# Optimization experiments

Hardware: AMD Instinct MI355X
Metric: run time of the kernel (lower is better)

The kernel has to match this reference:

```python
import math
import jax, jax.numpy as jnp
from jax import lax
import numpy as np

D_MODEL = 1024
BATCH = 8
SEQ = 4096
DEPTH = 4

CTX_LEN = 256
GRID_W = 64

N_HEADS = 8
QK_NOPE_DIM = 128
QK_ROPE_DIM = 64
V_HEAD_DIM = 128
Q_LORA_RANK = 256
KV_LORA_RANK = 256
ROPE_BASE = 10000.0
Q_BLOCK = 128
MLA_SCALE = (QK_NOPE_DIM + QK_ROPE_DIM) ** -0.5
MLA_WIDTH = N_HEADS * V_HEAD_DIM

S5_WIDTH = 1024
S5_GROUP = 16
S5_GROUPS = S5_WIDTH // S5_GROUP
S5_STATE = 64
DT_MIN = 1e-3
DT_MAX = 1e-1

D_FF = 2816
FFN_RESIDUAL_WEIGHT = 0.5
N_ADA = 9
EPS = 1e-6

IN_SPLITS = (Q_LORA_RANK, KV_LORA_RANK, QK_ROPE_DIM, S5_WIDTH, D_MODEL)
IN_COLS = Q_LORA_RANK + KV_LORA_RANK + QK_ROPE_DIM + S5_WIDTH + 2 * D_MODEL


def rmsnorm(x, g):
    xf = x.astype(jnp.float32)
    y = xf * lax.rsqrt(jnp.mean(xf * xf, axis=-1, keepdims=True) + EPS)
    return (y * g.astype(jnp.float32)).astype(x.dtype)


def sublayer_in(h, g_pre, mod, s):
    return rmsnorm(h, g_pre) * (1 + mod[:, 3 * s + 1]) + mod[:, 3 * s]


def sublayer_out(h, y, g_post, mod, s, weight):
    return h + weight * mod[:, 3 * s + 2] * rmsnorm(y, g_post)


def swiglu(h, w_gate, w_up, w_down):
    return (jax.nn.silu(h @ w_gate) * (h @ w_up)) @ w_down


def axial_rope_tables(n_tokens):
    rows = n_tokens // GRID_W
    row = jnp.repeat(jnp.arange(rows, dtype=jnp.float32), GRID_W)
    col = jnp.tile(jnp.arange(GRID_W, dtype=jnp.float32), rows)
    n_freq = QK_ROPE_DIM // 4
    inv_freq = ROPE_BASE ** (-jnp.arange(n_freq, dtype=jnp.float32) / n_freq)
    ang_r = row[:, None] * inv_freq
    ang_c = col[:, None] * inv_freq
    ang = jnp.concatenate([ang_r, ang_r, ang_c, ang_c], axis=-1)
    return jnp.cos(ang), jnp.sin(ang)


def rotate_blocks(x):
    xb = x.reshape(x.shape[:-1] + (2, 2, QK_ROPE_DIM // 4))
    rot = jnp.stack([-xb[..., 1, :], xb[..., 0, :]], axis=-2)
    return rot.reshape(x.shape)


def apply_rope(x, cos, sin):
    return x * cos + rotate_blocks(x) * sin


def split_in_proj(z):
    idx = np.cumsum(IN_SPLITS).tolist()
    return jnp.split(z, idx, axis=-1)


def mla_queries(c_q, q_norm, w_uq):
    B, L = c_q.shape[:2]
    q = (rmsnorm(c_q, q_norm) @ w_uq).reshape(B, L, N_HEADS, QK_NOPE_DIM + QK_ROPE_DIM)
    return q[..., :QK_NOPE_DIM], q[..., QK_NOPE_DIM:]


def mla_keys_values(c_kv, kv_norm, w_ukv):
    B, L = c_kv.shape[:2]
    kv = (rmsnorm(c_kv, kv_norm) @ w_ukv).reshape(B, L, N_HEADS, QK_NOPE_DIM + V_HEAD_DIM)
    return kv[..., :QK_NOPE_DIM], kv[..., QK_NOPE_DIM:]


def mla_attend(q_n, q_r, k_n, k_r, v):
    s = jnp.einsum('bqhd,bkhd->bhqk', q_n, k_n) + jnp.einsum('bqhr,bkr->bhqk', q_r, k_r)
    p = jax.nn.softmax(s.astype(jnp.float32) * MLA_SCALE, axis=-1).astype(v.dtype)
    return jnp.einsum('bhqk,bkhd->bqhd', p, v)


def s5_discretise(a_re, a_im, log_dt, b_re, b_im):
    a = lax.complex(a_re.astype(jnp.float32), a_im.astype(jnp.float32))
    dt = jnp.exp(log_dt.astype(jnp.float32))[:, None]
    a_bar = jnp.exp(a * dt)
    b = lax.complex(b_re.astype(jnp.float32), b_im.astype(jnp.float32))
    b_bar = ((a_bar - 1.0) / a)[..., None] * b
    return a_bar, b_bar


def ssm_combine(e1, e2):
    a1, b1 = e1
    a2, b2 = e2
    return a1 * a2, a2 * b1 + b2


def s5_scan(u, a_bar, b_bar, reverse, init):
    L = u.shape[1]
    bu = jnp.einsum('blgc,gnc->blgn', u.astype(jnp.float32).astype(jnp.complex64), b_bar)
    if init is not None:
        first = L - 1 if reverse else 0
        bu = bu.at[:, first].add(a_bar * init)
    a = jnp.broadcast_to(a_bar, (1, L) + a_bar.shape)
    _, xs = lax.associative_scan(ssm_combine, (a, bu), reverse=reverse, axis=1)
    return xs


def s5_readout(xs, c_mat):
    return jnp.einsum('blgn,gcn->blgc', xs, c_mat).real


def s5_bidirectional(u_x, u_c, a_re, a_im, log_dt, b_re, b_im, c_re, c_im, d_skip, need_ctx_out):
    B, L, _ = u_x.shape
    Lc = u_c.shape[1]
    ux = u_x.reshape(B, L, S5_GROUPS, S5_GROUP)
    uc = u_c.reshape(B, Lc, S5_GROUPS, S5_GROUP)
    d32 = d_skip.astype(jnp.float32)
    y_x = d32 * u_x.astype(jnp.float32)
    y_c = d32 * u_c.astype(jnp.float32) if need_ctx_out else None
    for direction in range(2):
        reverse = direction == 1
        a_bar, b_bar = s5_discretise(a_re[direction], a_im[direction], log_dt[direction],
                                     b_re[direction], b_im[direction])
        c_mat = lax.complex(c_re[direction].astype(jnp.float32), c_im[direction].astype(jnp.float32))
        xs_c = s5_scan(uc, a_bar, b_bar, reverse, None)
        s_ctx = xs_c[:, 0] if reverse else xs_c[:, -1]
        xs_x = s5_scan(ux, a_bar, b_bar, reverse, s_ctx)
        y_x = y_x + s5_readout(xs_x, c_mat).reshape(B, L, S5_WIDTH)
        if need_ctx_out:
            y_c = y_c + s5_readout(xs_c, c_mat).reshape(B, Lc, S5_WIDTH)
    y_x = y_x.astype(u_x.dtype)
    if need_ctx_out:
        y_c = y_c.astype(u_c.dtype)
    return y_x, y_c


def s5_glu(y, glu_w, glu_b):
    z = jax.nn.gelu(y)
    return z * jax.nn.sigmoid(z @ glu_w + glu_b)


def token_mixer(h_x, h_c, cos, sin, need_ctx_out, w_in, q_norm, w_uq, kv_norm, w_ukv, w_o_mla,
                a_re, a_im, log_dt, b_re, b_im, c_re, c_im, d_skip, glu_w, glu_b, w_o_s5, w_out):
    B, L, _ = h_x.shape
    Lc = h_c.shape[1]
    cq_x, ckv_x, kr_x, u_x, gm_x, gs_x = split_in_proj(h_x @ w_in)
    cq_c, ckv_c, kr_c, u_c, gm_c, gs_c = split_in_proj(h_c @ w_in)

    qn_x, qr_x = mla_queries(cq_x, q_norm, w_uq)
    qr_x = apply_rope(qr_x, cos[:, None, :], sin[:, None, :])
    kr_x = apply_rope(kr_x, cos, sin)
    kn_x, v_x = mla_keys_values(ckv_x, kv_norm, w_ukv)
    kn_c, v_c = mla_keys_values(ckv_c, kv_norm, w_ukv)
    kn_all = jnp.concatenate([kn_x, kn_c], axis=1)
    kr_all = jnp.concatenate([kr_x, kr_c], axis=1)
    v_all = jnp.concatenate([v_x, v_c], axis=1)
    nb = L // Q_BLOCK

    def to_blocks(t):
        return jnp.moveaxis(t.reshape((B, nb, Q_BLOCK) + t.shape[2:]), 1, 0)

    o_x = lax.map(lambda qb: mla_attend(qb[0], qb[1], kn_all, kr_all, v_all),
                  (to_blocks(qn_x), to_blocks(qr_x)))
    o_x = jnp.moveaxis(o_x, 0, 1).reshape(B, L, MLA_WIDTH)
    y_mla_x = o_x @ w_o_mla

    s_x, s_c = s5_bidirectional(u_x, u_c, a_re, a_im, log_dt, b_re, b_im, c_re, c_im, d_skip, need_ctx_out)
    y_s5_x = s5_glu(s_x, glu_w, glu_b) @ w_o_s5

    y_x = (jax.nn.sigmoid(gm_x) * y_mla_x + jax.nn.sigmoid(gs_x) * y_s5_x) @ w_out
    if not need_ctx_out:
        return y_x, None
    qn_c, qr_c = mla_queries(cq_c, q_norm, w_uq)
    o_c = mla_attend(qn_c, qr_c, kn_c, kr_c, v_c).reshape(B, Lc, MLA_WIDTH)
    y_mla_c = o_c @ w_o_mla
    y_s5_c = s5_glu(s_c, glu_w, glu_b) @ w_o_s5
    y_c = (jax.nn.sigmoid(gm_c) * y_mla_c + jax.nn.sigmoid(gs_c) * y_s5_c) @ w_out
    return y_x, y_c


def setup_inputs(seed: int = 0) -> dict:
    key = jax.random.key(seed)
    ks = jax.random.split(key, 32)
    f32 = jnp.float32

    def nrm(k, shape, scale):
        return jax.random.normal(k, shape, f32) * scale

    def gain(k, shape):
        return 1.0 + 0.05 * jax.random.normal(k, shape, f32)

    ssm_shape = (DEPTH, 2, S5_GROUPS, S5_STATE)
    n_idx = jnp.arange(S5_STATE, dtype=f32)
    a_re = -0.5 + 0.01 * jax.random.normal(ks[14], ssm_shape, f32)
    a_im = jnp.pi * n_idx + 0.01 * jax.random.normal(ks[15], ssm_shape, f32)
    return {
        'x': nrm(ks[0], (BATCH, SEQ, D_MODEL), 1.0),
        'c': nrm(ks[1], (BATCH, D_MODEL), 1.0),
        'ctx': nrm(ks[2], (BATCH, CTX_LEN, D_MODEL), 1.0),
        'c_ctx': nrm(ks[3], (D_MODEL,), 1.0),
        'ada_w': nrm(ks[4], (DEPTH, D_MODEL, N_ADA * D_MODEL), 0.02),
        'ada_b': nrm(ks[5], (DEPTH, N_ADA * D_MODEL), 0.01),
        'norm_pre': gain(ks[6], (DEPTH, 3, D_MODEL)),
        'norm_post': gain(ks[7], (DEPTH, 3, D_MODEL)),
        'ffn_w_gate': nrm(ks[8], (DEPTH, 2, D_MODEL, D_FF), D_MODEL ** -0.5),
        'ffn_w_up': nrm(ks[9], (DEPTH, 2, D_MODEL, D_FF), D_MODEL ** -0.5),
        'ffn_w_down': nrm(ks[10], (DEPTH, 2, D_FF, D_MODEL), D_FF ** -0.5),
        'w_in': nrm(ks[11], (DEPTH, D_MODEL, IN_COLS), D_MODEL ** -0.5),
        'q_norm': gain(ks[12], (DEPTH, Q_LORA_RANK)),
        'w_uq': nrm(ks[13], (DEPTH, Q_LORA_RANK, N_HEADS * (QK_NOPE_DIM + QK_ROPE_DIM)), Q_LORA_RANK ** -0.5),
        'kv_norm': gain(ks[16], (DEPTH, KV_LORA_RANK)),
        'w_ukv': nrm(ks[17], (DEPTH, KV_LORA_RANK, N_HEADS * (QK_NOPE_DIM + V_HEAD_DIM)), KV_LORA_RANK ** -0.5),
        'w_o_mla': nrm(ks[18], (DEPTH, MLA_WIDTH, D_MODEL), MLA_WIDTH ** -0.5),
        's5_a_re': a_re,
        's5_a_im': a_im,
        's5_log_dt': jax.random.uniform(ks[19], (DEPTH, 2, S5_GROUPS), f32,
                                        minval=math.log(DT_MIN), maxval=math.log(DT_MAX)),
        's5_b_re': nrm(ks[20], (DEPTH, 2, S5_GROUPS, S5_STATE, S5_GROUP), (2 * S5_GROUP) ** -0.5),
        's5_b_im': nrm(ks[21], (DEPTH, 2, S5_GROUPS, S5_STATE, S5_GROUP), (2 * S5_GROUP) ** -0.5),
        's5_c_re': nrm(ks[22], (DEPTH, 2, S5_GROUPS, S5_GROUP, S5_STATE), S5_STATE ** -0.5),
        's5_c_im': nrm(ks[23], (DEPTH, 2, S5_GROUPS, S5_GROUP, S5_STATE), S5_STATE ** -0.5),
        's5_d': nrm(ks[24], (DEPTH, S5_WIDTH), 1.0),
        'glu_w': nrm(ks[25], (DEPTH, S5_WIDTH, S5_WIDTH), S5_WIDTH ** -0.5),
        'glu_b': nrm(ks[26], (DEPTH, S5_WIDTH), 0.01),
        'w_o_s5': nrm(ks[27], (DEPTH, S5_WIDTH, D_MODEL), S5_WIDTH ** -0.5),
        'w_out': nrm(ks[28], (DEPTH, D_MODEL, D_MODEL), D_MODEL ** -0.5),
    }


def reference(x, c, ctx, c_ctx, ada_w, ada_b, norm_pre, norm_post, ffn_w_gate, ffn_w_up, ffn_w_down,
              w_in, q_norm, w_uq, kv_norm, w_ukv, w_o_mla, s5_a_re, s5_a_im, s5_log_dt,
              s5_b_re, s5_b_im, s5_c_re, s5_c_im, s5_d, glu_w, glu_b, w_o_s5, w_out):
    B, L, _ = x.shape
    cos, sin = axial_rope_tables(L)
# ... rest of the reference not shown
```

## Files before the change

### kernel.hip

```cpp
#include <hip/hip_runtime.h>
#include <hip/hip_cooperative_groups.h>
#include <cstdio>
#include <cstdint>
namespace cg = cooperative_groups;
#ifndef MK_MULTI
#define MK_MULTI 0
#endif
#ifndef MK_PROBE
#define MK_PROBE 0
#endif
namespace pg8 {
#define PG8_LAS __attribute__((address_space(3)))
typedef unsigned short bf16_t;
typedef short bf16x8 __attribute__((ext_vector_type(8)));
typedef float f32x4 __attribute__((ext_vector_type(4)));
typedef unsigned u32x4 __attribute__((ext_vector_type(4)));
constexpr int BM = 256, BK = 64, HALF = 128, HTB = HALF * BK * 2  , STAGE_BYTES = 8 * HTB, NXCD = 8, WGM = 8;

__host__ __device__ __forceinline__ int lds_byte(int r, int c) { const int st = (r >> 4) * 2 + (c >> 5), rr = r & 15, cc = c & 31, ob = rr * 64 + cc * 2; return st * 1024 + (ob ^ (((ob >> 9) & 1) << 5)); }
__host__ __device__ __forceinline__ void stage_rc(int b, int& R, int& C) { const int st = b / 1024, sb = b % 1024, swz = sb ^ (((sb >> 9) & 1) << 5); R = (st >> 1) * 16 + swz / 64; C = (st & 1) * 32 + (swz % 64) / 2; }
__host__ __device__ __forceinline__ int perm32(int rho) { const int n = rho >> 4, i = rho & 15; return 8 * (i >> 2) + 4 * n + (i & 3); }

struct Unit { int pm, pn; };
struct Gemm { const bf16_t* A; const bf16_t* Bt; int M, N, K, lda; };

struct StaticOrder {
    int nM, nN, nwg, G, c;
    __host__ __device__ void init(int M, int N, int G_, int c_) { nM = M / BM; nN = N / BM; nwg = nM * nN; G = G_; c = c_; }
    __host__ __device__ bool next(int i, Unit& u) const {
        const long L = (long)i * G + c; if (L >= nwg) return false;
        int wgid = (int)L; { const int q = nwg / NXCD, r = nwg % NXCD, xcd = wgid % NXCD, off = wgid / NXCD; wgid = (xcd < r ? xcd * (q + 1) : r * (q + 1) + (xcd - r) * q) + off; }
        const int nig = WGM * nN, gid = wgid / nig, fm = gid * WGM, gsz = (nM - fm) < WGM ? (nM - fm) : WGM;
        u.pm = fm + ((wgid % nig) % gsz); u.pn = (wgid % nig) / gsz; return true;
    }
    __device__ __forceinline__ void a_ready(const Unit&) const {}
    __device__ __forceinline__ void done(const Unit&) const {}
};

__device__ __forceinline__ unsigned cvt_pk_bf16(float lo, float hi) { unsigned r; asm volatile("v_cvt_pk_bf16_f32 %0, %1, %2" : "=v"(r) : "v"(lo), "v"(hi)); return r; }
template <class Epi, class Sched, bool ALIGN_EPI = false, bool SP2 = false>
__device__ __forceinline__ void gemm_phase(PG8_LAS unsigned char* lds, const Gemm g, const Sched& S, const Epi& E, const int tid) {
    const int wid = __builtin_amdgcn_readfirstlane(tid >> 6), lane = tid & 63, wr = wid >> 2, wc = wid & 3, fr = lane & 15, fq = lane >> 4;
    const int K = g.K, nt = K / BK;
    unsigned voffA[2], voffB[2];
#pragma unroll
    for (int i = 0; i < 2; ++i) { int R, C; stage_rc(tid * 16 + i * 8192, R, C); const int Rb = Epi::PERM ? ((R & ~31) + perm32(R & 31)) : R;
        voffA[i] = (unsigned)(R * g.lda + C) * 2u; voffB[i] = (unsigned)(Rb * K + C) * 2u; }
    const size_t kstep = (size_t)(BK * 2);
    const size_t hstep = (size_t)HALF * K * 2;
    const size_t tstep = 2 * hstep; const size_t hstepA = (size_t)HALF * g.lda * 2, tstepA = 2 * hstepA;
    const unsigned ldsw = (unsigned)wid * 1024u;
    const int aoff = lds_byte(wr * 64 + fr, fq * 8), boff = lds_byte(wc * 32 + fr, fq * 8);
#define PG8_SA(b, h) (((b) * 2 + (h)) * HTB)
#define PG8_SB(b, h) ((4 + (b) * 2 + (h)) * HTB)
#define PG8_STAGE(bufoff, gbase, voff) do { _Pragma("unroll") for (int _i = 0; _i < 2; ++_i) \
        __builtin_amdgcn_global_load_lds((const unsigned*)((const char*)(gbase) + (voff)[_i]), (PG8_LAS unsigned*)(lds + (bufoff) + ldsw + _i * 8192), 16, 0, 0); } while (0)
#define PG8_LDA(dst, b, h) do { _Pragma("unroll") for (int m = 0; m < 4; ++m) _Pragma("unroll") for (int k = 0; k < 2; ++k) dst[m][k] = *(const PG8_LAS bf16x8*)(lds + PG8_SA(b, h) + aoff + m * 2048 + k * 1024); } while (0)
#define PG8_LDB(dst, b, h) do { _Pragma("unroll") for (int n = 0; n < 2; ++n) _Pragma("unroll") for (int k = 0; k < 2; ++k) dst[n][k] = *(const PG8_LAS bf16x8*)(lds + PG8_SB(b, h) + boff + n * 2048 + k * 1024); } while (0)
#define PG8_MMA(ai, bj, At, Bt) do { __builtin_amdgcn_s_setprio(1); _Pragma("unroll") for (int m = 0; m < 4; ++m) _Pragma("unroll") for (int n = 0; n < 2; ++n) _Pragma("unroll") for (int k = 0; k < 2; ++k) \
        acc[ai][bj][m][n] = __builtin_amdgcn_mfma_f32_16x16x32_bf16(Bt[n][k], At[m][k], acc[ai][bj][m][n], 0, 0, 0); __builtin_amdgcn_s_setprio(0); } while (0)
#define PG8_WAIT_V(n) asm volatile("s_waitcnt vmcnt(" #n ")" ::: "memory")
#define PG8_WAIT_L(n) asm volatile("s_waitcnt lgkmcnt(" #n ")" ::: "memory")
#define PG8_BAR __builtin_amdgcn_s_barrier()
#define PG8_SCHED __builtin_amdgcn_sched_barrier(0)
    Unit cur, nxt; int ui = 0;
    if (!S.next(0, cur)) return;
    f32x4 acc[2][2][4][2];
#pragma unroll
    for (int a = 0; a < 2; ++a)
#pragma unroll
        for (int b = 0; b < 2; ++b)
#pragma unroll
            for (int m = 0; m < 4; ++m)
#pragma unroll
                for (int n = 0; n < 2; ++n) acc[a][b][m][n] = (f32x4){0.f, 0.f, 0.f, 0.f};
    bf16x8 At[4][2], B0[2][2], B1[2][2];
    const char* cA = (const char*)g.A + (size_t)cur.pm * tstepA; const char* cB = (const char*)g.Bt + (size_t)cur.pn * tstep;
    S.a_ready(cur);
    if constexpr (SP2) {
        PG8_STAGE(PG8_SB(0, 0), cB, voffB); PG8_STAGE(PG8_SB(0, 1), cB + hstep, voffB); PG8_STAGE(PG8_SA(0, 0), cA, voffA); PG8_STAGE(PG8_SA(0, 1), cA + hstepA, voffA);
        if (wr == 1) PG8_BAR;
        PG8_WAIT_V(2); PG8_BAR;
        PG8_STAGE(PG8_SB(1, 0), cB + kstep, voffB); PG8_STAGE(PG8_SA(1, 0), cA + kstep, voffA); PG8_STAGE(PG8_SB(1, 1), cB + hstep + kstep, voffB);
        PG8_WAIT_V(6); PG8_BAR;
    } else {
        PG8_STAGE(PG8_SB(0, 0), cB, voffB); PG8_STAGE(PG8_SA(0, 0), cA, voffA); PG8_STAGE(PG8_SB(0, 1), cB + hstep, voffB); PG8_STAGE(PG8_SA(0, 1), cA + hstepA, voffA);
        if (wr == 1) PG8_BAR;
        PG8_WAIT_V(4); PG8_BAR;
        PG8_STAGE(PG8_SB(1, 0), cB + kstep, voffB); PG8_STAGE(PG8_SA(1, 0), cA + kstep, voffA); PG8_STAGE(PG8_SB(1, 1), cB + hstep + kstep, voffB);
        PG8_WAIT_V(6); PG8_BAR;
    }
    for (;;) {
        const bool has_next = S.next(ui + 1, nxt);
        const char* nA = has_next ? (const char*)g.A + (size_t)nxt.pm * tstepA : cA; const char* nB = has_next ? (const char*)g.Bt + (size_t)nxt.pn * tstep : cB;
        for (int t = 0; t < nt; t += 2) {
            const bool last = (t == nt - 2);
            const char* a1 = cA + (size_t)(t + 1) * kstep;
            const char* a2 = last ? nA : cA + (size_t)(t + 2) * kstep; const char* b2 = last ? nB : cB + (size_t)(t + 2) * kstep;
            const char* a3 = a2 + kstep; const char* b3 = b2 + kstep;
            if (last && has_next) S.a_ready(nxt);
            if constexpr (SP2) {
            PG8_LDB(B0, 0, 0); PG8_LDB(B1, 0, 1); PG8_SCHED; PG8_LDA(At, 0, 0); PG8_STAGE(PG8_SA(1, 1), a1 + hstepA, voffA);
            PG8_WAIT_V(8); PG8_WAIT_L(0); PG8_BAR; PG8_MMA(0, 0, At, B0); PG8_MMA(0, 1, At, B1); PG8_BAR; PG8_SCHED;
            PG8_LDA(At, 0, 1); PG8_STAGE(PG8_SB(0, 0), b2, voffB); PG8_STAGE(PG8_SB(0, 1), b2 + hstep, voffB); PG8_STAGE(PG8_SA(0, 0), a2, voffA);
            PG8_WAIT_V(8); PG8_WAIT_L(0); PG8_BAR; PG8_MMA(1, 0, At, B0); PG8_MMA(1, 1, At, B1); PG8_BAR; PG8_SCHED;
            PG8_LDB(B0, 1, 0); PG8_LDB(B1, 1, 1); PG8_SCHED; PG8_LDA(At, 1, 0); PG8_STAGE(PG8_SA(0, 1), a2 + hstepA, voffA);
            PG8_WAIT_V(8); PG8_WAIT_L(0); PG8_BAR; PG8_MMA(0, 0, At, B0); PG8_MMA(0, 1, At, B1); PG8_BAR; PG8_SCHED;
            PG8_LDA(At, 1, 1); PG8_STAGE(PG8_SB(1, 0), b3, voffB); PG8_STAGE(PG8_SB(1, 1), b3 + hstep, voffB); PG8_STAGE(PG8_SA(1, 0), a3, voffA);
            PG8_WAIT_V(8); PG8_WAIT_L(0); PG8_BAR; PG8_MMA(1, 0, At, B0); PG8_MMA(1, 1, At, B1); PG8_BAR; PG8_SCHED;
            } else {
            PG8_LDB(B0, 0, 0); PG8_SCHED; PG8_LDA(At, 0, 0); PG8_STAGE(PG8_SA(1, 1), a1 + hstepA, voffA);
            PG8_WAIT_L(8); PG8_BAR; PG8_WAIT_L(0); PG8_MMA(0, 0, At, B0); PG8_BAR; PG8_SCHED;
            PG8_LDB(B1, 0, 1); PG8_STAGE(PG8_SB(0, 0), b2, voffB);
            PG8_BAR; PG8_WAIT_L(0); PG8_MMA(0, 1, At, B1); PG8_BAR;
            PG8_LDA(At, 0, 1); PG8_STAGE(PG8_SA(0, 0), a2, voffA);
            PG8_BAR; PG8_WAIT_L(0); PG8_MMA(1, 0, At, B0); PG8_BAR; PG8_SCHED;
            PG8_STAGE(PG8_SB(0, 1), b2 + hstep, voffB);
            PG8_WAIT_V(6); PG8_BAR; PG8_MMA(1, 1, At, B1); PG8_BAR;
            PG8_LDB(B0, 1, 0); PG8_SCHED; PG8_LDA(At, 1, 0); PG8_STAGE(PG8_SA(0, 1), a2 + hstepA, voffA);
            PG8_WAIT_L(8); PG8_BAR; PG8_WAIT_L(0); PG8_MMA(0, 0, At, B0); PG8_BAR; PG8_SCHED;
            PG8_LDB(B1, 1, 1); PG8_STAGE(PG8_SB(1, 0), b3, voffB);
            PG8_BAR; PG8_WAIT_L(0); PG8_MMA(0, 1, At, B1); PG8_BAR;
            PG8_LDA(At, 1, 1); PG8_STAGE(PG8_SA(1, 0), a3, voffA);
            PG8_BAR; PG8_WAIT_L(0); PG8_MMA(1, 0, At, B0); PG8_BAR; PG8_SCHED;
            PG8_STAGE(PG8_SB(1, 1), b3 + hstep, voffB);
            PG8_WAIT_V(6); PG8_BAR; PG8_MMA(1, 1, At, B1); PG8_BAR;
            }
        }
        if constexpr (ALIGN_EPI) { if (wr == 0) PG8_BAR; }
        if constexpr (!Epi::AFTER_DRAIN) { E(acc, cur, wr, wc, fr, fq); S.done(cur); }
        if (!has_next) break;
#pragma unroll
        for (int a = 0; a < 2; ++a)
#pragma unroll
            for (int b = 0; b < 2; ++b)
#pragma unroll
                for (int m = 0; m < 4; ++m)
#pragma unroll
                    for (int n = 0; n < 2; ++n) acc[a][b][m][n] = (f32x4){0.f, 0.f, 0.f, 0.f};
        cur = nxt; cA = nA; cB = nB; ++ui;
        if constexpr (ALIGN_EPI) { if (wr == 1) PG8_BAR; }
    }
    PG8_WAIT_V(0);
    if constexpr (!ALIGN_EPI) { if (wr == 0) PG8_BAR; }
    PG8_BAR;
    if constexpr (Epi::AFTER_DRAIN) { E.fused(acc, cur, wr, wc, fr, fq, lds, wid, lane); S.done(cur); }
#undef PG8_SA
#undef PG8_SB
#undef PG8_STAGE
#undef PG8_LDA
#undef PG8_LDB
#undef PG8_MMA
#undef PG8_WAIT_V
#undef PG8_WAIT_L
#undef PG8_BAR
#undef PG8_SCHED
}
}
using pg8::bf16_t; using pg8::f32x4; using pg8::u32x4; using pg8::bf16x8; using pg8::Unit;
#define LAS __attribute__((address_space(3)))
typedef float f32x16 __attribute__((ext_vector_type(16)));
typedef unsigned u32x2 __attribute__((ext_vector_type(2)));
typedef short s16x4 __attribute__((ext_vector_type(4)));
constexpr int NB = 8, SEQ = 4096, CTXL = 256, DM = 1024, FF = 2816, DEPTH = 4, NH = 8;
constexpr int R_LAT = NB * SEQ, R_CTX = NB * CTXL, R = R_LAT + R_CTX;
constexpr float EPS = 1e-6f;
constexpr int NCH = 34;
constexpr size_t W_GUA = 0, W_DA = W_GUA + (size_t)5632 * 1024, W_GUB = W_DA + (size_t)1024 * 2816, W_DB = W_GUB + (size_t)5632 * 1024,
                 W_IN = W_DB + (size_t)1024 * 2816, W_UQ = W_IN + (size_t)3840 * 1024, W_UKV = W_UQ + (size_t)1536 * 256, W_OMLA = W_UKV + (size_t)2048 * 256,
                 W_GLU = W_OMLA + (size_t)1024 * 1024, W_OS5 = W_GLU + (size_t)1024 * 1024, W_OUT = W_OS5 + (size_t)1024 * 1024, W_END = W_OUT + (size_t)1024 * 1024;
constexpr size_t al256(size_t x) { return (x + 255) & ~(size_t)255; }
constexpr size_t WS_MOD = 0;
constexpr size_t WS_ROPE = WS_MOD + al256((size_t)4 * 9 * 9216 * 4);
constexpr size_t WS_YSS = WS_ROPE + al256(64 * 16 * 8);
constexpr size_t WS_CSS = WS_YSS + al256((size_t)R * 16 * 4);
constexpr size_t WS_S5E = WS_CSS + al256((size_t)R * 8 * 4);
constexpr size_t S5_WE_BYTES = (size_t)2 * 64 * 128 * 256 * 2, S5_WY_BYTES = (size_t)64 * 256 * 512 * 2;
constexpr size_t WS_XC = WS_S5E + al256(S5_WE_BYTES + S5_WY_BYTES);
constexpr size_t WS_WL = WS_XC + al256((size_t)R_CTX * DM * 4);
constexpr size_t WS_H = WS_WL + al256(W_END * 2);
constexpr size_t WS_BIG = WS_H + al256((size_t)R * DM * 2);
constexpr size_t B_CQ = 0, B_U = B_CQ + (size_t)R * 768 * 2, B_Q = B_U + (size_t)R * 1024 * 2, B_KV = B_Q + (size_t)R * 1536 * 2, B_SG = B_KV + (size_t)R * 2048 * 2, B_END = B_SG + (size_t)R * 2048 * 2;
constexpr size_t B_ACT = 0, B_Y = (size_t)R * FF * 2;
constexpr size_t B_T = B_Q, B_G = B_KV, B_M = B_U;
static_assert(B_Y >= B_T + (size_t)R * 1024 * 2 && B_Y + (size_t)R * 1024 * 2 <= B_SG, "Y overlay");
constexpr size_t WS_END = WS_BIG + B_END;
constexpr int LDS_BYTES = 272 * 528 + 16384 + 256;

__device__ __forceinline__ float bf2f(unsigned h) { return __uint_as_float(h << 16); }
__device__ __forceinline__ unsigned pk2(float lo, float hi) { return pg8::cvt_pk_bf16(lo, hi); }
__device__ __forceinline__ float sigm(float x) { return __builtin_amdgcn_rcpf(1.f + __builtin_amdgcn_exp2f(-1.4426950408889634f * x)); }
__device__ __forceinline__ float gelu_tanh(float x) { return x * sigm(1.5957691216057308f * (x + 0.044715f * x * x * x)); }
__device__ __forceinline__ void unpack8(const u32x4 w, float (&f)[8]) {
    f[0] = bf2f(w.x & 0xffffu); f[1] = __uint_as_float(w.x & 0xffff0000u); f[2] = bf2f(w.y & 0xffffu); f[3] = __uint_as_float(w.y & 0xffff0000u);
    f[4] = bf2f(w.z & 0xffffu); f[5] = __uint_as_float(w.z & 0xffff0000u); f[6] = bf2f(w.w & 0xffffu); f[7] = __uint_as_float(w.w & 0xffff0000u);
}
__device__ __forceinline__ u32x4 pack8(const float (&f)[8]) { u32x4 w; w.x = pk2(f[0], f[1]); w.y = pk2(f[2], f[3]); w.z = pk2(f[4], f[5]); w.w = pk2(f[6], f[7]); return w; }
__device__ __forceinline__ float wave_sum(float v) {
#pragma unroll
    for (int o = 1; o < 64; o <<= 1) v += __shfl_xor(v, o);
    return v;
}
__device__ __forceinline__ void rope8(float (&v)[8], int row, int wc, int fq, const float* tab) {
    const int t = row & 4095, pos = (wc & 1) ? (t & 63) : (t >> 6);
    const f32x4* tp = (const f32x4*)(tab + (pos * 16 + 8 * (fq & 1)) * 2);
    const f32x4 t0 = tp[0], t1 = tp[1], t2 = tp[2], t3 = tp[3];
    const float cs[8] = {t0[0], t0[2], t1[0], t1[2], t2[0], t2[2], t3[0], t3[2]}, sn[8] = {t0[1], t0[3], t1[1], t1[3], t2[1], t2[3], t3[1], t3[3]};
    const float sgn = (fq < 2) ? -1.f : 1.f;
#pragma unroll
    for (int j = 0; j < 8; ++j) { const float p = __shfl_xor(v[j], 32); v[j] = v[j] * cs[j] + sgn * p * sn[j]; }
}

struct Epi {
    static constexpr bool PERM = true, AFTER_DRAIN = false;
    int mode;
    bf16_t* o0; bf16_t* o1; bf16_t* o2; const bf16_t* i0; const bf16_t* i1; float* ss; const float* css; const float* bias; const float* rope;
    __device__ __forceinline__ void operator()(const f32x4 (&acc)[2][2][4][2], const Unit& u, int wr, int wc, int fr, int fq) const {
        const int row0 = u.pm * 256 + wr * 64 + fr, cb = wc * 32 + 8 * fq, pn = u.pn;
        if (mode == 0) {
            bf16_t* base = o0 + (size_t)pn * 128 + cb;
#pragma unroll
            for (int ai = 0; ai < 2; ++ai)
#pragma unroll
                for (int m = 0; m < 4; ++m) { const int row = row0 + ai * 128 + m * 16; float v[8];
#pragma unroll
                    for (int n = 0; n < 2; ++n)
#pragma unroll
                        for (int j = 0; j < 4; ++j) { const float g = acc[ai][0][m][n][j], up = acc[ai][1][m][n][j]; v[4 * n + j] = g * sigm(g) * up; }
                    *(u32x4*)(base + (size_t)row * FF) = pack8(v); }
        } else if (mode == 1) {
            bf16_t* base = o0 + pn * 256 + cb;
#pragma unroll
            for (int ai = 0; ai < 2; ++ai)
#pragma unroll
                for (int m = 0; m < 4; ++m) { const int row = row0 + ai * 128 + m * 16; float s = 0.f;
#pragma unroll
                    for (int bj = 0; bj < 2; ++bj) { float v[8];
#pragma unroll
                        for (int n = 0; n < 2; ++n)
#pragma unroll
                            for (int j = 0; j < 4; ++j) { const float x = acc[ai][bj][m][n][j]; v[4 * n + j] = x; s += x * x; }
                        *(u32x4*)(base + (size_t)row * 1024 + bj * 128) = pack8(v); }
                    s += __shfl_xor(s, 16); s += __shfl_xor(s, 32);
                    if (fq == 0) ss[row * 16 + pn * 4 + wc] = s; }
        } else if (mode == 2) {
            bf16_t* dst; int ldc;
            if (pn < 3) { dst = o0 + pn * 256; ldc = 768; } else if (pn < 7) { dst = o1 + (pn - 3) * 256; ldc = 1024; } else { dst = o2 + (pn - 7) * 256; ldc = 2048; }
            const bool sg = pn >= 7, docss = pn < 2, dorope = (pn == 2) && (u.pm < 128) && (wc < 2);
            dst += cb;
#pragma unroll
            for (int ai = 0; ai < 2; ++ai)
#pragma unroll
                for (int m = 0; m < 4; ++m) { const int row = row0 + ai * 128 + m * 16; float s = 0.f;
#pragma unroll
                    for (int bj = 0; bj < 2; ++bj) { float v[8];
#pragma unroll
                        for (int n = 0; n < 2; ++n)
#pragma unroll
                            for (int j = 0; j < 4; ++j) { float x = acc[ai][bj][m][n][j]; if (sg) x = sigm(x); v[4 * n + j] = x; s += x * x; }
                        if (bj == 0 && dorope) rope8(v, row, wc, fq, rope);
                        *(u32x4*)(dst + (size_t)row * ldc + bj * 128) = pack8(v); }
                    if (docss) { s += __shfl_xor(s, 16); s += __shfl_xor(s, 32); if (fq == 0) ss[row * 8 + pn * 4 + wc] = s; } }
        } else if (mode == 3 || mode == 4) {
            const int ldc = (mode == 3) ? 1536 : 2048; const float* cp = css + ((mode == 3) ? 0 : 4);
            const bool dorope = (mode == 3) && (pn >= 4) && (u.pm < 128);
            bf16_t* dst = o0 + pn * 256 + cb;
#pragma unroll
            for (int ai = 0; ai < 2; ++ai)
#pragma unroll
                for (int m = 0; m < 4; ++m) { const int row = row0 + ai * 128 + m * 16; const f32x4 c4 = *(const f32x4*)(cp + row * 8);
                    const float rs = 1.0f / sqrtf(((c4[0] + c4[1]) + (c4[2] + c4[3])) * (1.0f / 256.0f) + EPS);
#pragma unroll
                    for (int bj = 0; bj < 2; ++bj) { float v[8];
#pragma unroll
                        for (int n = 0; n < 2; ++n)
#pragma unroll
                            for (int j = 0; j < 4; ++j) v[4 * n + j] = acc[ai][bj][m][n][j] * rs;
                        if (dorope) rope8(v, row, wc, fq, rope);
                        *(u32x4*)(dst + (size_t)row * ldc + bj * 128) = pack8(v); } }
        } else {
            const int col = pn * 256 + cb;
#pragma unroll
            for (int ai = 0; ai < 2; ++ai)
#pragma unroll
                for (int m = 0; m < 4; ++m) { const int row = row0 + ai * 128 + m * 16;
#pragma unroll
                    for (int bj = 0; bj < 2; ++bj) { const int c = col + bj * 128; float v[8], a[8], b[8];
#pragma unroll
                        for (int n = 0; n < 2; ++n)
#pragma unroll
                            for (int j = 0; j < 4; ++j) v[4 * n + j] = acc[ai][bj][m][n][j];
                        if (mode == 5) { unpack8(*(const u32x4*)(i0 + (size_t)row * 1024 + c), a); const f32x4 b0 = *(const f32x4*)(bias + c), b1 = *(const f32x4*)(bias + c + 4);
#pragma unroll
                            for (int j = 0; j < 4; ++j) { v[j] = a[j] * sigm(v[j] + b0[j]); v[4 + j] = a[4 + j] * sigm(v[4 + j] + b1[j]); } }
                        else if (mode == 6) { unpack8(*(const u32x4*)(i0 + (size_t)row * 2048 + c), a);
#pragma unroll
                            for (int j = 0; j < 8; ++j) v[j] = a[j] * v[j]; }
                        else { unpack8(*(const u32x4*)(i0 + (size_t)row * 1024 + c), a); unpack8(*(const u32x4*)(i1 + (size_t)row * 2048 + c), b);
#pragma unroll
                            for (int j = 0; j < 8; ++j) v[j] = a[j] + b[j] * v[j]; }
                        *(u32x4*)(o0 + (size_t)row * 1024 + c) = pack8(v); } }
        }
    }
};
__device__ __forceinline__ void conv_item(const float* W, int ldsrc, int srccol, const float* kscale, bf16_t* WT, int K, int n0, int k0, LAS float* scr, int lane) {
    if (srccol >= 0) {
#pragma unroll 8
        for (int i = 0; i < 32; ++i) { const int kk = 2 * i + (lane >> 5); float w = W[(size_t)(k0 + kk) * ldsrc + srccol + (lane & 31)]; if (kscale) w *= kscale[k0 + kk]; scr[kk * 33 + (lane & 31)] = w; }
    } else {
#pragma unroll 8
        for (int i = 0; i < 32; ++i) { const int kk = 2 * i + (lane >> 5); scr[kk * 33 + (lane & 31)] = 0.f; }
    }
    asm volatile("s_waitcnt lgkmcnt(0)" ::: "memory");
    const int c = lane & 7;
#pragma unroll
    for (int j = 0; j < 4; ++j) { const int n = (lane >> 3) + 8 * j; const LAS float* s = scr + (8 * c) * 33 + n;
        u32x4 o; o.x = pk2(s[0 * 33], s[1 * 33]); o.y = pk2(s[2 * 33], s[3 * 33]); o.z = pk2(s[4 * 33], s[5 * 33]); o.w = pk2(s[6 * 33], s[7 * 33]);
        *(u32x4*)(WT + (size_t)(n0 + n) * K + k0 + 8 * c) = o; }
    asm volatile("s_waitcnt lgkmcnt(0)" ::: "memory");
}
struct WPtrs { const float *gate, *up, *down, *win, *qn, *wuq, *kvn, *wukv, *womla, *glu, *wos5, *wout; };
__device__ __forceinline__ void conv_layer(const WPtrs& P, int l, bf16_t* WL, LAS unsigned char* lds, int gw, int NGW, int wave, int lane) {
    LAS float* scr = (LAS float*)(lds + wave * 16384);
    constexpr int I_GU = 16 * 176, I_D = 44 * 32, I_IN = 16 * 120, I_UQ = 4 * 48, I_UKV = 4 * 64, I_SQ = 16 * 32;
    constexpr int NIT = 2 * I_GU + 2 * I_D + I_IN + I_UQ + I_UKV + 4 * I_SQ;
// ... 155 lines not shown
        const int g = item & 63, b = item >> 6;
#pragma unroll 1
        for (int d = 0; d < 2; ++d) {
            bf16x8 bw[8];
            { const bf16_t* wp = WEt + ((size_t)(d * 64 + g) * 128 + 16 * w + fr) * 256 + 8 * q;
#pragma unroll
              for (int kk = 0; kk < 8; ++kk) bw[kk] = *(const bf16x8*)(wp + 32 * kk); }
            float tr = 1.f, ti = 0.f, xr = 0.f, xi = 0.f;
            if (w == 0) { float cr, ci; s5_abar(P, (l * 2 + d) * 64 + g, lane, tr, ti, cr, ci);
#pragma unroll
                for (int k = 0; k < 4; ++k) { const float n_r = tr * tr - ti * ti, n_i = 2.f * tr * ti; tr = n_r; ti = n_i; } }
            bf16x8 af[8], an[8];
            S5_LOADA(af, 0);
#pragma unroll 1
            for (int i = 0; i < 17; ++i) {
                const int tile = (d == 0 || i == 0) ? i : 17 - i;
                if (i < 16) { const int tn = (d == 0) ? i + 1 : 16 - i; S5_LOADA(an, tn); }
                f32x4 acc = {0.f, 0.f, 0.f, 0.f};
#pragma unroll
                for (int kk = 0; kk < 8; ++kk) acc = __builtin_amdgcn_mfma_f32_16x16x32_bf16(af[kk], bw[kk], acc, 0, 0, 0);
                LAS float* et = ET + (i & 1) * 2048;
#pragma unroll
                for (int r = 0; r < 4; ++r) et[(4 * q + r) * 128 + 16 * w + fr] = acc[r];
                __syncthreads();
                if (w == 0) {
                    float er[16], ei[16];
#pragma unroll
                    for (int c = 0; c < 16; ++c) { er[c] = et[c * 128 + lane]; ei[c] = et[c * 128 + 64 + lane]; }
#pragma unroll
                    for (int cc = 0; cc < 16; ++cc) { const int c = d ? 15 - cc : cc;
                        LAS bf16_t* xp = (LAS bf16_t*)(XIN + (16 * tile + c) * XP) + d * 128;
                        xp[lane] = (bf16_t)(pk2(xr, 0.f) & 0xffffu); xp[64 + lane] = (bf16_t)(pk2(xi, 0.f) & 0xffffu);
                        const float nxr = tr * xr - ti * xi + er[c], nxi = tr * xi + ti * xr + ei[c]; xr = nxr; xi = nxi; }
                }
#pragma unroll
                for (int kk = 0; kk < 8; ++kk) af[kk] = an[kk];
            }
            __syncthreads();
        }
#pragma unroll 1
        for (int nt = 0; nt < 2; ++nt) {
            bf16x8 by[16];
            { const bf16_t* wp = WYt + ((size_t)g * 256 + 32 * w + 16 * nt + fr) * 512 + 8 * q;
#pragma unroll
              for (int kk = 0; kk < 16; ++kk) by[kk] = *(const bf16x8*)(wp + 32 * kk); }
            bf16x8 af[8], an[8];
            S5_LOADA(af, 0);
#pragma unroll 1
            for (int tile = 0; tile < 17; ++tile) {
                if (tile < 16) S5_LOADA(an, tile + 1);
                f32x4 acc = {0.f, 0.f, 0.f, 0.f};
#pragma unroll
                for (int kk = 0; kk < 8; ++kk) acc = __builtin_amdgcn_mfma_f32_16x16x32_bf16(af[kk], by[kk], acc, 0, 0, 0);
                const LAS unsigned char* xq = XIN + (16 * tile + fr) * XP + 16 * q;
#pragma unroll
                for (int kk = 0; kk < 8; ++kk) { const bf16x8 xf = *(const LAS bf16x8*)(xq + 64 * kk); acc = __builtin_amdgcn_mfma_f32_16x16x32_bf16(xf, by[8 + kk], acc, 0, 0, 0); }
                const int t = 2 * w + nt;
#pragma unroll
                for (int r = 0; r < 4; ++r) { const int row = s5_chunk_row(b, 16 * tile + 4 * q + r) + t;
                    T[(size_t)row * 1024 + g * 16 + fr] = (bf16_t)(pk2(gelu_tanh(acc[r]), 0.f) & 0xffffu); }
#pragma unroll
                for (int kk = 0; kk < 8; ++kk) af[kk] = an[kk];
            }
        }
        __syncthreads();
    }
#undef S5_LOADA
}
__device__ __forceinline__ s16x4 vtr(const LAS unsigned char* p) { return __builtin_bit_cast(s16x4, __builtin_amdgcn_ds_read_tr16_b64_v4i16((LAS s16x4*)p)); }
__device__ __forceinline__ void attn_phase(LAS unsigned char* lds, const bf16_t* Q, const bf16_t* KV, const bf16_t* CQ, bf16_t* O, const int tid) {
    const int lane = tid & 63, wid = __builtin_amdgcn_readfirstlane(tid >> 6), r32 = lane & 31, hi = lane >> 5;
    constexpr int KP = 400, VP = 320, BUFB = 64 * KP + 64 * VP;
    const float C = 0.07216878364870322f * 1.4426950408889634f;
    const int kn_row = tid >> 4, kn_ch = tid & 15, kr_row = tid >> 3, kr_ch = tid & 7;
    for (int ui = 0;; ++ui) {
        const int unit = ui * (int)gridDim.x + (int)blockIdx.x; if (unit >= 1024 + 64) break;
        int b, h, qb;
        if (unit < 1024) { const int bh = unit >> 4; qb = unit & 15; b = bh >> 3; h = bh & 7; } else { const int bh = unit - 1024; qb = 16; b = bh >> 3; h = bh & 7; }
        const int qrow0 = (qb < 16) ? b * 4096 + qb * 256 : R_LAT + b * 256;
        const int NT = (qb < 16) ? 68 : 4;
        const bf16_t* qp = Q + (size_t)(qrow0 + wid * 32 + r32) * 1536;
        bf16x8 qf[12];
#pragma unroll
        for (int s = 0; s < 8; ++s) qf[s] = *(const bf16x8*)(qp + h * 128 + 16 * s + 8 * hi);
#pragma unroll
        for (int s = 0; s < 4; ++s) qf[8 + s] = *(const bf16x8*)(qp + 1024 + h * 64 + 16 * s + 8 * hi);
        u32x4 sk0, sk1, skr, sv0, sv1;
#define ATT_KROW(t) ((qb < 16) ? (((t) < 64) ? b * 4096 + (t) * 64 : R_LAT + b * 256 + ((t) - 64) * 64) : R_LAT + b * 256 + (t) * 64)
#define ATT_LOAD(t) do { const int kr0_ = ATT_KROW(t); const bf16_t* kvp_ = KV + (size_t)(kr0_ + kn_row) * 2048 + h * 256 + kn_ch * 8; \
        sk0 = *(const u32x4*)kvp_; sk1 = *(const u32x4*)(kvp_ + 32 * 2048); sv0 = *(const u32x4*)(kvp_ + 128); sv1 = *(const u32x4*)(kvp_ + 128 + 32 * 2048); \
        skr = *(const u32x4*)(CQ + (size_t)(kr0_ + kr_row) * 768 + 512 + kr_ch * 8); } while (0)
#define ATT_STORE(buf) do { LAS unsigned char* kb_ = lds + (buf) * BUFB; LAS unsigned char* vb_ = kb_ + 64 * KP; \
        *(LAS u32x4*)(kb_ + kn_row * KP + kn_ch * 16) = sk0; *(LAS u32x4*)(kb_ + (kn_row + 32) * KP + kn_ch * 16) = sk1; *(LAS u32x4*)(kb_ + kr_row * KP + 256 + kr_ch * 16) = skr; \
        *(LAS u32x4*)(vb_ + kn_row * VP + kn_ch * 16) = sv0; *(LAS u32x4*)(vb_ + (kn_row + 32) * VP + kn_ch * 16) = sv1; } while (0)
        ATT_LOAD(0); ATT_STORE(0);
        __syncthreads();
        float mrun = -1e30f, lrun = 0.f;
        f32x16 o[4];
#pragma unroll
        for (int d = 0; d < 4; ++d)
#pragma unroll
            for (int r = 0; r < 16; ++r) o[d][r] = 0.f;
        for (int t = 0; t < NT; ++t) {
            const int cur = t & 1;
            if (t + 1 < NT) ATT_LOAD(t + 1);
            f32x16 p0, p1;
#pragma unroll
            for (int r = 0; r < 16; ++r) { p0[r] = 0.f; p1[r] = 0.f; }
            { const LAS unsigned char* kb = lds + cur * BUFB + r32 * KP + hi * 16;
#pragma unroll
              for (int s = 0; s < 12; ++s) { const bf16x8 k0 = *(const LAS bf16x8*)(kb + s * 32), k1 = *(const LAS bf16x8*)(kb + 32 * KP + s * 32);
                  p0 = __builtin_amdgcn_mfma_f32_32x32x16_bf16(k0, qf[s], p0, 0, 0, 0); p1 = __builtin_amdgcn_mfma_f32_32x32x16_bf16(k1, qf[s], p1, 0, 0, 0); } }
            float mx = p0[0];
#pragma unroll
            for (int r = 0; r < 16; ++r) { mx = fmaxf(mx, p0[r]); mx = fmaxf(mx, p1[r]); }
            mx = fmaxf(mx, __shfl_xor(mx, 32));
            const float mn = fmaxf(mrun, mx * C), alpha = __builtin_amdgcn_exp2f(mrun - mn); mrun = mn;
            float rsum = 0.f;
#pragma unroll
            for (int r = 0; r < 16; ++r) { p0[r] = __builtin_amdgcn_exp2f(p0[r] * C - mn); p1[r] = __builtin_amdgcn_exp2f(p1[r] * C - mn); rsum += p0[r] + p1[r]; }
            lrun = lrun * alpha + rsum;
#pragma unroll
            for (int d = 0; d < 4; ++d)
#pragma unroll
                for (int r = 0; r < 16; ++r) o[d][r] *= alpha;
            bf16x8 pf[4];
            { u32x4 w;
              w.x = pk2(p0[0], p0[1]); w.y = pk2(p0[2], p0[3]); w.z = pk2(p0[4], p0[5]); w.w = pk2(p0[6], p0[7]); pf[0] = __builtin_bit_cast(bf16x8, w);
              w.x = pk2(p0[8], p0[9]); w.y = pk2(p0[10], p0[11]); w.z = pk2(p0[12], p0[13]); w.w = pk2(p0[14], p0[15]); pf[1] = __builtin_bit_cast(bf16x8, w);
              w.x = pk2(p1[0], p1[1]); w.y = pk2(p1[2], p1[3]); w.z = pk2(p1[4], p1[5]); w.w = pk2(p1[6], p1[7]); pf[2] = __builtin_bit_cast(bf16x8, w);
              w.x = pk2(p1[8], p1[9]); w.y = pk2(p1[10], p1[11]); w.z = pk2(p1[12], p1[13]); w.w = pk2(p1[14], p1[15]); pf[3] = __builtin_bit_cast(bf16x8, w); }
            { const LAS unsigned char* vb = lds + cur * BUFB + 64 * KP + (4 * hi + ((lane & 15) >> 2)) * VP + (16 * ((lane >> 4) & 1) + 4 * (lane & 3)) * 2;
#pragma unroll
              for (int d = 0; d < 4; ++d)
#pragma unroll
                  for (int s = 0; s < 4; ++s) { const s16x4 lo = vtr(vb + s * 16 * VP + d * 64), hh = vtr(vb + s * 16 * VP + 8 * VP + d * 64);
                      const bf16x8 vf = (bf16x8){lo[0], lo[1], lo[2], lo[3], hh[0], hh[1], hh[2], hh[3]};
                      o[d] = __builtin_amdgcn_mfma_f32_32x32x16_bf16(vf, pf[s], o[d], 0, 0, 0); } }
            if (t + 1 < NT) ATT_STORE(cur ^ 1);
            __syncthreads();
        }
        const float inv = 1.0f / (lrun + __shfl_xor(lrun, 32));
        bf16_t* op = O + (size_t)(qrow0 + wid * 32 + r32) * 1024 + h * 128;
#pragma unroll
        for (int d = 0; d < 4; ++d)
#pragma unroll
            for (int i4 = 0; i4 < 4; ++i4) { u32x2 w; w.x = pk2(o[d][4 * i4] * inv, o[d][4 * i4 + 1] * inv); w.y = pk2(o[d][4 * i4 + 2] * inv, o[d][4 * i4 + 3] * inv);
                *(u32x2*)(op + 32 * d + 8 * i4 + 4 * hi) = w; }
    }
#undef ATT_KROW
#undef ATT_LOAD
#undef ATT_STORE
}
#define DERIVE_PTRS float* MOD = (float*)(ws + WS_MOD); float* ROPE = (float*)(ws + WS_ROPE); float* YSS = (float*)(ws + WS_YSS); float* CSS = (float*)(ws + WS_CSS); bf16_t* WEt = (bf16_t*)(ws + WS_S5E); bf16_t* WYt = (bf16_t*)(ws + WS_S5E + S5_WE_BYTES); float* XC = (float*)(ws + WS_XC); bf16_t* WL = (bf16_t*)(ws + WS_WL); bf16_t* H = (bf16_t*)(ws + WS_H); unsigned char* big = ws + WS_BIG; bf16_t* CQ = (bf16_t*)(big + B_CQ); bf16_t* U = (bf16_t*)(big + B_U); bf16_t* Qb = (bf16_t*)(big + B_Q); bf16_t* KVb = (bf16_t*)(big + B_KV); bf16_t* SG = (bf16_t*)(big + B_SG); bf16_t* ACT = (bf16_t*)(big + B_ACT); bf16_t* Y = (bf16_t*)(big + B_Y); bf16_t* T = (bf16_t*)(big + B_T); bf16_t* Gb = (bf16_t*)(big + B_G); bf16_t* Mb = (bf16_t*)(big + B_M); bf16_t* Ob = H;
constexpr int NSTEPS = 2 + 14 * DEPTH;
struct Args { const float* in[29]; float* out; unsigned char* ws; int ph_lo, ph_hi; };
__global__ void __launch_bounds__(512, 2) mk_fwd(Args a) {
    extern __shared__ __attribute__((aligned(16))) unsigned char lds_raw[];
    cg::grid_group grid = cg::this_grid();
    LAS unsigned char* lds = (LAS unsigned char*)lds_raw;
    const int G = gridDim.x, NGW = G * 8;
    WPtrs WP{a.in[8], a.in[9], a.in[10], a.in[11], a.in[12], a.in[13], a.in[14], a.in[15], a.in[16], a.in[25], a.in[27], a.in[28]};
    S5In SP{a.in[17], a.in[18], a.in[19], a.in[20], a.in[21], a.in[22], a.in[23], a.in[24]};
#pragma unroll 1
    for (int step = a.ph_lo; step < a.ph_hi; ++step) {
        int tid = threadIdx.x; asm volatile("" : "+v"(tid));
        const int lane = tid & 63, wave = __builtin_amdgcn_readfirstlane(tid >> 6), gw = blockIdx.x * 8 + wave;
        unsigned char* ws = a.ws; asm volatile("" : "+s"(ws));
        DERIVE_PTRS
        int l = 0, p = -1;
        if (step >= 2) { l = (step - 2) / 14; p = (step - 2) % 14; }
        if (step == 0) mods_phase(a.in[1], a.in[3], a.in[4], a.in[5], MOD, ROPE, lds, tid);
        if (step == 0 || (p == 13 && l < DEPTH - 1)) conv_layer(WP, step == 0 ? 0 : l + 1, WL, lds, gw, NGW, wave, lane);
        if (p == 2 && blockIdx.x < 64) s5_prep(SP, l, blockIdx.x, WEt, WYt, lds, tid);
        if (step == 1 || p == 2 || p == 10 || p == 13) {
            int s, nl, ns;
            if (step == 1) { s = -1; nl = 0; ns = 0; } else if (p == 2) { s = 0; nl = l; ns = 1; } else if (p == 10) { s = 1; nl = l; ns = 2; } else { s = 2; nl = (l < DEPTH - 1) ? l + 1 : -1; ns = 0; }
            e_phase(a.in[0], a.in[2], a.out, XC, Y, YSS, MOD, a.in[6], a.in[7], H, l, s, nl, ns, gw, NGW, lane);
        }
        if (p == 0 || p == 1 || p == 3 || p == 4 || p == 7 || p == 8 || p == 9 || p == 11 || p == 12) {
            const int ng = (p == 4 || p == 8) ? 2 : 1;
#pragma unroll 1
            for (int gi = 0; gi < ng; ++gi) {
                pg8::Gemm g; Epi E; E.o0 = nullptr; E.o1 = nullptr; E.o2 = nullptr; E.i0 = nullptr; E.i1 = nullptr; E.ss = nullptr; E.css = CSS; E.bias = nullptr; E.rope = ROPE; E.mode = 0;
                g.M = R;
                if (p == 0 || p == 11) { g.A = H; g.Bt = WL + (p == 0 ? W_GUA : W_GUB); g.N = 5632; g.K = 1024; g.lda = 1024; E.mode = 0; E.o0 = ACT; }
                else if (p == 1 || p == 12) { g.A = ACT; g.Bt = WL + (p == 1 ? W_DA : W_DB); g.N = 1024; g.K = FF; g.lda = FF; E.mode = 1; E.o0 = Y; E.ss = YSS; }
                else if (p == 3) { g.A = H; g.Bt = WL + W_IN; g.N = 3840; g.K = 1024; g.lda = 1024; E.mode = 2; E.o0 = CQ; E.o1 = U; E.o2 = SG; E.ss = CSS; }
                else if (p == 4 && gi == 0) { g.A = CQ; g.Bt = WL + W_UQ; g.N = 1536; g.K = 256; g.lda = 768; E.mode = 3; E.o0 = Qb; }
                else if (p == 4) { g.A = CQ + 256; g.Bt = WL + W_UKV; g.N = 2048; g.K = 256; g.lda = 768; E.mode = 4; E.o0 = KVb; }
                else if (p == 7) { g.A = T; g.Bt = WL + W_GLU; g.N = 1024; g.K = 1024; g.lda = 1024; E.mode = 5; E.o0 = Gb; E.i0 = T; E.bias = a.in[26] + l * 1024; }
                else if (p == 8 && gi == 0) { g.A = Ob; g.Bt = WL + W_OMLA; g.N = 1024; g.K = 1024; g.lda = 1024; E.mode = 6; E.o0 = Mb; E.i0 = SG; }
                else if (p == 8) { g.A = Gb; g.Bt = WL + W_OS5; g.N = 1024; g.K = 1024; g.lda = 1024; E.mode = 7; E.o0 = Mb; E.i0 = Mb; E.i1 = SG + 1024; }
                else { g.A = Mb; g.Bt = WL + W_OUT; g.N = 1024; g.K = 1024; g.lda = 1024; E.mode = 1; E.o0 = Y; E.ss = YSS; }
                pg8::StaticOrder S; S.init(R, g.N, G, (int)blockIdx.x);
                pg8::gemm_phase<Epi, pg8::StaticOrder, true, true>(lds, g, S, E, tid);
#if MK_PROBE == 3
                if (p == 0 || p == 11) { __syncthreads(); pg8::gemm_phase<Epi, pg8::StaticOrder, true, true>(lds, g, S, E, tid); }
#endif
            }
        }
        if (p == 5) {
#pragma unroll 1
            for (int rep = 0; rep < (MK_PROBE == 1 ? 2 : 1); ++rep) attn_phase(lds, Qb, KVb, CQ, Ob, tid); }
        if (p == 6) {
#pragma unroll 1
            for (int rep = 0; rep < (MK_PROBE == 2 ? 2 : 1); ++rep) s5_main(SP, l, U, WEt, WYt, T, lds, tid); }
        if (step + 1 < a.ph_hi) { grid.sync();
#if MK_PROBE == 4
            grid.sync(); grid.sync();
#endif
        }
    }
}

extern "C" void kernel_launch(void* const* d_in, const int* in_sizes, int n_in, void* d_out, int out_size, void* d_ws, size_t ws_size, hipStream_t stream) {
    static int grid = 0;
    if (grid == 0) {
        if (n_in != 29 || out_size != R_LAT * DM || ws_size < WS_END) { fprintf(stderr, "kernel_launch: unexpected problem (n_in %d out %d ws %zu need %zu)\n", n_in, out_size, ws_size, (size_t)WS_END); grid = -1; return; }
        int dev = 0, cus = 0, per_cu = 0;
        if (hipGetDevice(&dev) != hipSuccess || hipDeviceGetAttribute(&cus, hipDeviceAttributeMultiprocessorCount, dev) != hipSuccess) { grid = -1; return; }
        if (hipFuncSetAttribute((const void*)mk_fwd, hipFuncAttributeMaxDynamicSharedMemorySize, LDS_BYTES) != hipSuccess) { fprintf(stderr, "kernel_launch: hipFuncSetAttribute failed\n"); grid = -1; return; }
        if (hipOccupancyMaxActiveBlocksPerMultiprocessor(&per_cu, (const void*)mk_fwd, 512, LDS_BYTES) != hipSuccess || per_cu < 1) { fprintf(stderr, "kernel_launch: occupancy query says %d\n", per_cu); per_cu = 1; }
        (void)hipGetLastError();
        grid = cus * 1;
    }
    if (grid < 0) return;
    Args a{};
    for (int i = 0; i < 29; ++i) a.in[i] = (const float*)d_in[i];
    a.out = (float*)d_out; a.ws = (unsigned char*)d_ws;
#if MK_MULTI
    for (int s = 0; s < NSTEPS; ++s) { a.ph_lo = s; a.ph_hi = s + 1; void* args[] = {&a};
        hipError_t e = hipLaunchCooperativeKernel((const void*)mk_fwd, dim3(grid), dim3(512), args, LDS_BYTES, stream);
        if (e != hipSuccess) { fprintf(stderr, "cooperative launch %d failed: %s\n", s, hipGetErrorString(e)); break; } }
#else
    a.ph_lo = 0; a.ph_hi = NSTEPS; void* args[] = {&a};
    hipError_t e = hipLaunchCooperativeKernel((const void*)mk_fwd, dim3(grid), dim3(512), args, LDS_BYTES, stream);
    if (e != hipSuccess) fprintf(stderr, "cooperative launch failed: %s (grid %d)\n", hipGetErrorString(e), grid);
#endif
}
```

Baseline: 15.22 ms.

## Replace cooperative grid.sync with hierarchical per-XCD atomic barrier

Adds a two-level grid barrier in a zeroed control region of the workspace. Blocks first count themselves per XCD, then arrive on a per-XCD counter, and one leader per XCD arrives on a top-level counter, so cross-die atomic traffic drops compared with the flat cooperative grid.sync. The first step still uses grid.sync so every block's XCD registration is visible before the hierarchical barrier starts. It adds a memset launch per call and spin-timeout logic, and relies on hand-placed fences for correctness.

```diff
diff --git a/kernel.hip b/kernel.hip
--- a/kernel.hip
+++ b/kernel.hip
@@ -170,7 +170,8 @@
                  W_IN = W_DB + (size_t)1024 * 2816, W_UQ = W_IN + (size_t)3840 * 1024, W_UKV = W_UQ + (size_t)1536 * 256, W_OMLA = W_UKV + (size_t)2048 * 256,
                  W_GLU = W_OMLA + (size_t)1024 * 1024, W_OS5 = W_GLU + (size_t)1024 * 1024, W_OUT = W_OS5 + (size_t)1024 * 1024, W_END = W_OUT + (size_t)1024 * 1024;
 constexpr size_t al256(size_t x) { return (x + 255) & ~(size_t)255; }
-constexpr size_t WS_MOD = 0;
+constexpr size_t WS_CTL = 0, CTL_BYTES = 16384;
+constexpr size_t WS_MOD = WS_CTL + CTL_BYTES;
 constexpr size_t WS_ROPE = WS_MOD + al256((size_t)4 * 9 * 9216 * 4);
 constexpr size_t WS_YSS = WS_ROPE + al256(64 * 16 * 8);
 constexpr size_t WS_CSS = WS_YSS + al256((size_t)R * 16 * 4);
@@ -632,6 +633,74 @@
 #undef ATT_LOAD
 #undef ATT_STORE
 }
+#define XB_TMO      128
+#define XB_XCNT(j)  (256  + 64 * (j))
+#define XB_XSUB(j)  (1280 + 64 * (j))
+#define XB_XGEN(j)  (2304 + 64 * (j))
+#define XB_TOP      3328
+#define XB_TOPGEN   3392
+#define XCD_BAR_WORDS 3456
+#define XB_SPIN_CAP (1u << 18)
+
+__device__ __forceinline__ unsigned xb_ld(unsigned* p)              { return __hip_atomic_load(p, __ATOMIC_RELAXED, __HIP_MEMORY_SCOPE_AGENT); }
+__device__ __forceinline__ unsigned xb_add(unsigned* p, unsigned v) { return __hip_atomic_fetch_add(p, v, __ATOMIC_RELAXED, __HIP_MEMORY_SCOPE_AGENT); }
+__device__ __forceinline__ unsigned xb_xcc_id() { return (unsigned)__builtin_amdgcn_s_getreg((3 << 11) | 20) & 0xFu; }
+#define XB_SPIN(cond, bar) do { unsigned _sp = 0; while (cond) { __builtin_amdgcn_s_sleep(1); \
+    if ((++_sp & 255u) == 0u) { if (xb_ld(&(bar)[XB_TMO])) break; if (_sp > XB_SPIN_CAP) { atomicAdd(&(bar)[XB_TMO], 1u); break; } } } } while (0)
+
+struct XcdBarrier {
+    unsigned* bar; unsigned x;
+    volatile LAS unsigned* st;
+};
+
+__device__ __forceinline__ XcdBarrier xcd_barrier_post(unsigned* bar, volatile LAS unsigned* st) {
+    XcdBarrier b; b.bar = bar; b.x = xb_xcc_id(); b.st = st;
+    if (threadIdx.x == 0) (void)xb_add(&bar[XB_XCNT(b.x)], 1u);
+    return b;
+}
+__device__ __forceinline__ void xcd_barrier_complete(unsigned* bar, unsigned x, unsigned& nloc, unsigned& nx) {
+    const unsigned G = gridDim.x * gridDim.y * gridDim.z;
+    unsigned sum, cnt, mine, sp = 0u;
+    for (;;) {
+        sum = 0u; cnt = 0u; mine = 0u;
+#pragma unroll
+        for (unsigned j = 0; j < 16; ++j) { const unsigned c = xb_ld(&bar[XB_XCNT(j)]); sum += c; cnt += (c > 0u) ? 1u : 0u; mine = (j == x) ? c : mine; }
+        if (sum == G) break;
+        __builtin_amdgcn_s_sleep(1);
+        if ((++sp & 255u) == 0u) { if (xb_ld(&bar[XB_TMO])) break; if (sp > XB_SPIN_CAP) { atomicAdd(&bar[XB_TMO], 1u); break; } }
+    }
+    nloc = mine > 0u ? mine : 1u; nx = cnt > 0u ? cnt : 1u;
+}
+
+__device__ __forceinline__ void xcd_barrier(const XcdBarrier& b) {
+    asm volatile("s_waitcnt vmcnt(0)" ::: "memory");
+    __syncthreads();
+    if (threadIdx.x == 0) {
+        unsigned* bar = b.bar;
+        __builtin_amdgcn_s_waitcnt(0);
+        unsigned nloc = b.st[0], nx = b.st[1];
+        if (nloc == 0u) { xcd_barrier_complete(bar, b.x, nloc, nx); b.st[0] = nloc; b.st[1] = nx; }
+        const unsigned old = xb_add(&bar[XB_XSUB(b.x)], 1u);
+        const unsigned gen = old / nloc;
+        if (old + 1u == (gen + 1u) * nloc) {
+            __builtin_amdgcn_fence(__ATOMIC_RELEASE, "agent");
+            asm volatile("s_waitcnt vmcnt(0)" ::: "memory");
+            const unsigned og = xb_add(&bar[XB_TOP], 1u);
+            const unsigned tg = og / nx;
+            if (og + 1u == (tg + 1u) * nx) xb_add(&bar[XB_TOPGEN], 1u);
+            else XB_SPIN(xb_ld(&bar[XB_TOPGEN]) == tg, bar);
+            __builtin_amdgcn_fence(__ATOMIC_ACQUIRE, "agent");
+            xb_add(&bar[XB_XGEN(b.x)], 1u);
+            asm volatile("s_waitcnt vmcnt(0)" ::: "memory");
+        } else {
+            XB_SPIN(xb_ld(&bar[XB_XGEN(b.x)]) == gen, bar);
+            __builtin_amdgcn_fence(__ATOMIC_ACQUIRE, "agent");
+            asm volatile("s_waitcnt vmcnt(0)" ::: "memory");
+        }
+    }
+    __syncthreads();
+}
+
 #define DERIVE_PTRS float* MOD = (float*)(ws + WS_MOD); float* ROPE = (float*)(ws + WS_ROPE); float* YSS = (float*)(ws + WS_YSS); float* CSS = (float*)(ws + WS_CSS); bf16_t* WEt = (bf16_t*)(ws + WS_S5E); bf16_t* WYt = (bf16_t*)(ws + WS_S5E + S5_WE_BYTES); float* XC = (float*)(ws + WS_XC); bf16_t* WL = (bf16_t*)(ws + WS_WL); bf16_t* H = (bf16_t*)(ws + WS_H); unsigned char* big = ws + WS_BIG; bf16_t* CQ = (bf16_t*)(big + B_CQ); bf16_t* U = (bf16_t*)(big + B_U); bf16_t* Qb = (bf16_t*)(big + B_Q); bf16_t* KVb = (bf16_t*)(big + B_KV); bf16_t* SG = (bf16_t*)(big + B_SG); bf16_t* ACT = (bf16_t*)(big + B_ACT); bf16_t* Y = (bf16_t*)(big + B_Y); bf16_t* T = (bf16_t*)(big + B_T); bf16_t* Gb = (bf16_t*)(big + B_G); bf16_t* Mb = (bf16_t*)(big + B_M); bf16_t* Ob = H;
 constexpr int NSTEPS = 2 + 14 * DEPTH;
 struct Args { const float* in[29]; float* out; unsigned char* ws; int ph_lo, ph_hi; };
@@ -640,6 +709,11 @@
     cg::grid_group grid = cg::this_grid();
     LAS unsigned char* lds = (LAS unsigned char*)lds_raw;
     const int G = gridDim.x, NGW = G * 8;
+    volatile LAS unsigned* xst = (volatile LAS unsigned*)(lds + LDS_BYTES - 64);
+    if (threadIdx.x < 2) xst[threadIdx.x] = 0u;
+    __syncthreads();
+    XcdBarrier xbar; xbar.bar = (unsigned*)(a.ws + WS_CTL); xbar.x = 0; xbar.st = xst;
+    if (a.ph_hi - a.ph_lo > 1) xbar = xcd_barrier_post((unsigned*)(a.ws + WS_CTL), xst);
     WPtrs WP{a.in[8], a.in[9], a.in[10], a.in[11], a.in[12], a.in[13], a.in[14], a.in[15], a.in[16], a.in[25], a.in[27], a.in[28]};
     S5In SP{a.in[17], a.in[18], a.in[19], a.in[20], a.in[21], a.in[22], a.in[23], a.in[24]};
 #pragma unroll 1
@@ -686,9 +760,10 @@
         if (p == 6) {
 #pragma unroll 1
             for (int rep = 0; rep < (MK_PROBE == 2 ? 2 : 1); ++rep) s5_main(SP, l, U, WEt, WYt, T, lds, tid); }
-        if (step + 1 < a.ph_hi) { grid.sync();
+        if (step + 1 < a.ph_hi) {
+            if (step == a.ph_lo) grid.sync(); else xcd_barrier(xbar);
 #if MK_PROBE == 4
-            grid.sync(); grid.sync();
+            xcd_barrier(xbar); xcd_barrier(xbar);
 #endif
         }
     }
@@ -706,6 +781,7 @@
         grid = cus * 1;
     }
     if (grid < 0) return;
+    if (hipMemsetAsync((char*)d_ws + WS_CTL, 0, CTL_BYTES, stream) != hipSuccess) { fprintf(stderr, "kernel_launch: memset failed\n"); return; }
     Args a{};
     for (int i = 0; i < 29; ++i) a.in[i] = (const float*)d_in[i];
     a.out = (float*)d_out; a.ws = (unsigned char*)d_ws;
```

Result: faster. 14.24 ms (-6.4%).
